# Kernel tuning notes

Measured on AMD Instinct MI355X. Metric: run time of the kernel, lower is better.

Reference implementation:

```python
import math
import jax
import jax.numpy as jnp
from jax import lax
import numpy as np

D_MODEL = 1024
BATCH = 2
SEQ = 8192
DEPTH = 2

GRID_W = 64
CTX_LEN = 256

HY_W = 512
SHORT_K = 3
FILT_BANDS = 16
FILT_EMB = 1 + 2 * FILT_BANDS
FILT_W = 64
DECAY_TARGET = 1e-2
FAST_DECAY_PCT = 0.3
SLOW_DECAY_PCT = 1.5

MLA_HEADS = 8
MLA_NOPE = 64
MLA_ROPE = 32
MLA_V = 64
MLA_QK = MLA_NOPE + MLA_ROPE
MLA_Q_RANK = 256
MLA_KV_RANK = 128

SWA_HEADS = 8
SWA_KV_HEADS = 2
SWA_HD = 64
WINDOW = 128

N_BRANCH = 3
QBLOCK = 128
ROPE_BASE = 10000.0
EPS = 1e-6
NEG = -1e30
ALPHA = (2 * DEPTH) ** 0.25
BETA = (8 * DEPTH) ** -0.25

COLS = (3 * HY_W, HY_W,
        MLA_Q_RANK, MLA_KV_RANK, MLA_ROPE, MLA_HEADS * MLA_V,
        SWA_HEADS * SWA_HD, SWA_KV_HEADS * SWA_HD, SWA_KV_HEADS * SWA_HD, SWA_HEADS * SWA_HD,
        N_BRANCH * D_MODEL)
SPLITS = tuple(int(s) for s in np.cumsum(COLS)[:-1])
P_TOTAL = int(sum(COLS))


def _layer_norm(x, g=None, b=None):
    xf = x.astype(jnp.float32)
    mu = jnp.mean(xf, -1, keepdims=True)
    var = jnp.mean(jnp.square(xf - mu), -1, keepdims=True)
    y = (xf - mu) * lax.rsqrt(var + EPS)
    if g is not None:
        y = y * g.astype(jnp.float32) + b.astype(jnp.float32)
    return y.astype(x.dtype)


def _rms_norm(x, g):
    xf = x.astype(jnp.float32)
    y = xf * lax.rsqrt(jnp.mean(jnp.square(xf), -1, keepdims=True) + EPS) * g.astype(jnp.float32)
    return y.astype(x.dtype)


def _split_heads(t, h):
    return t.reshape(t.shape[:-1] + (h, t.shape[-1] // h))


def _rope_1d(x, pos):
    half = x.shape[-1] // 2
    inv = ROPE_BASE ** (-jnp.arange(half, dtype=jnp.float32) / half)
    ang = pos.astype(jnp.float32)[:, None] * inv[None, :]
    cos = jnp.cos(ang)[:, None, :]
    sin = jnp.sin(ang)[:, None, :]
    xf = x.astype(jnp.float32)
    x1, x2 = xf[..., :half], xf[..., half:]
    return jnp.concatenate([x1 * cos - x2 * sin, x1 * sin + x2 * cos], -1).astype(x.dtype)


def _rope_2d(x, rows, cols):
    h = x.shape[-1] // 2
    return jnp.concatenate([_rope_1d(x[..., :h], rows), _rope_1d(x[..., h:], cols)], -1)


def _short_conv(x, w, b):
    L = x.shape[1]
    pad = SHORT_K // 2
    xp = jnp.pad(x, ((0, 0), (pad, pad), (0, 0)))
    y = b
    for k in range(SHORT_K):
        y = y + xp[:, k:k + L] * w[k]
    return y


def _hyena_filters(L, p):
    t = jnp.linspace(0.0, 1.0, L, dtype=jnp.float32)[:, None]
    w = 2.0 * math.pi * jnp.arange(L, dtype=jnp.float32) / L
    f = jnp.linspace(1e-4, FILT_BANDS - 1, FILT_BANDS, dtype=jnp.float32)
    ang = w[:, None] * f[None, :]
    z = jnp.concatenate([t, jnp.cos(ang), -jnp.sin(ang)], -1)
    fr = p['filt_freq'].astype(jnp.float32)
    h = jnp.sin(fr * (z @ p['filt_w1'].astype(jnp.float32) + p['filt_b1'].astype(jnp.float32)))
    h = jnp.sin(fr * (h @ p['filt_w2'].astype(jnp.float32) + p['filt_b2'].astype(jnp.float32)))
    h = jnp.sin(fr * (h @ p['filt_w3'].astype(jnp.float32) + p['filt_b3'].astype(jnp.float32)))
    h = h @ p['filt_w_out'].astype(jnp.float32)
    min_decay = math.log(DECAY_TARGET) / SLOW_DECAY_PCT
    max_decay = math.log(DECAY_TARGET) / FAST_DECAY_PCT
    deltas = jnp.linspace(min_decay, max_decay, HY_W, dtype=jnp.float32)
    decay = jnp.exp(-t * jnp.abs(deltas)[None, :])
    h = h.reshape(L, 2, HY_W) * decay[:, None, :]
    return h[:, 0], h[:, 1]


def _bidir_long_conv(u, h_fwd, h_bwd, skip):
    L = u.shape[1]
    n = 2 * L
    k_full = jnp.concatenate([h_fwd, jnp.zeros((1, HY_W), jnp.float32), h_bwd[1:][::-1]], 0)
    uf = u.astype(jnp.float32)
    y = jnp.fft.irfft(jnp.fft.rfft(uf, n=n, axis=1) * jnp.fft.rfft(k_full, n=n, axis=0)[None], n=n, axis=1)[:, :L]
    return (y + uf * skip.astype(jnp.float32)).astype(u.dtype)


def _hyena_mixer(xv, p):
    L = xv.shape[1]
    z = _short_conv(xv, p['hy_conv_w'], p['hy_conv_b'])
    x0, x1, v = jnp.split(z, 3, axis=-1)
    h_fwd, h_bwd = _hyena_filters(L, p)
    return _bidir_long_conv(v * x1, h_fwd, h_bwd, p['hy_skip']) * x0


def _mla_q(cq, p, rows, cols):
    q = _split_heads(_rms_norm(cq, p['mla_q_norm']) @ p['mla_w_uq'], MLA_HEADS)
    q_nope, q_rope = q[..., :MLA_NOPE], q[..., MLA_NOPE:]
    if rows is not None:
        q_rope = _rope_2d(q_rope, rows, cols)
    return jnp.concatenate([q_nope, q_rope], -1)


def _mla_kv(ckv, kr, p, rows, cols):
    kv = _split_heads(_rms_norm(ckv, p['mla_kv_norm']) @ p['mla_w_ukv'], MLA_HEADS)
    k_nope, v = kv[..., :MLA_NOPE], kv[..., MLA_NOPE:]
    kr = kr[..., None, :]
    if rows is not None:
        kr = _rope_2d(kr, rows, cols)
    k = jnp.concatenate([k_nope, jnp.broadcast_to(kr, k_nope.shape[:-1] + (MLA_ROPE,))], -1)
    return k, v


def _dense_attention(q, k, v, scale):
    s = jnp.einsum('bqhd,bkhd->bhqk', q, k).astype(jnp.float32) * scale
    pr = jax.nn.softmax(s, -1).astype(v.dtype)
    return jnp.einsum('bhqk,bkhd->bqhd', pr, v)


def _block_dense_attention(q, k, v, scale):
    B, S, H, Dq = q.shape
    nb = S // QBLOCK
    qb = jnp.swapaxes(q.reshape(B, nb, QBLOCK, H, Dq), 0, 1)
    o = lax.map(lambda qi: _dense_attention(qi, k, v, scale), qb)
    return jnp.swapaxes(o, 0, 1).reshape(B, S, H * v.shape[-1])


def _swa_latent(q, k, v, kc, vc, sink):
    B, S, H, Dh = q.shape
    G = k.shape[2]
    R = H // G
    W = WINDOW
    nb = S // W
    Lc = kc.shape[1]
    scale = Dh ** -0.5
    qb = jnp.swapaxes(q.reshape(B, nb, W, G, R, Dh), 0, 1)
    pad = ((0, 0), (W, W), (0, 0), (0, 0))
    kp = jnp.pad(k, pad)
    vp = jnp.pad(v, pad)
    band = jnp.abs(W + jnp.arange(W)[:, None] - jnp.arange(3 * W)[None, :]) <= W
    sink_l = jnp.broadcast_to(sink.astype(jnp.float32).reshape(G, R)[None, :, :, None, None], (B, G, R, W, 1))

    def block(args):
        i, qi = args
        kw = lax.dynamic_slice_in_dim(kp, i * W, 3 * W, axis=1)
        vw = lax.dynamic_slice_in_dim(vp, i * W, 3 * W, axis=1)
        kpos = (i - 1) * W + jnp.arange(3 * W)
        valid = band & ((kpos >= 0) & (kpos < S))[None, :]
        s_w = jnp.einsum('bqgrd,bkgd->bgrqk', qi, kw).astype(jnp.float32) * scale
        s_w = jnp.where(valid, s_w, NEG)
        s_c = jnp.einsum('bqgrd,bkgd->bgrqk', qi, kc).astype(jnp.float32) * scale
        pr = jax.nn.softmax(jnp.concatenate([sink_l, s_c, s_w], -1), -1).astype(v.dtype)
        return (jnp.einsum('bgrqk,bkgd->bqgrd', pr[..., 1:1 + Lc], vc)
                + jnp.einsum('bgrqk,bkgd->bqgrd', pr[..., 1 + Lc:], vw))

    o = lax.map(block, (jnp.arange(nb), qb))
    return jnp.swapaxes(o, 0, 1).reshape(B, S, H * Dh)


def _swa_context(q, kc, vc, sink):
    B, Lc, H, Dh = q.shape
    G = kc.shape[2]
    R = H // G
    qg = q.reshape(B, Lc, G, R, Dh)
    s = jnp.einsum('bqgrd,bkgd->bgrqk', qg, kc).astype(jnp.float32) * (Dh ** -0.5)
    s_sink = jnp.broadcast_to(sink.astype(jnp.float32).reshape(G, R)[None, :, :, None, None], (B, G, R, Lc, 1))
    pr = jax.nn.softmax(jnp.concatenate([s_sink, s], -1), -1).astype(vc.dtype)
    return jnp.einsum('bgrqk,bkgd->bqgrd', pr[..., 1:], vc).reshape(B, Lc, H * Dh)


def _merge(y_hy, y_mla, y_swa, g, p):
    g_hy, g_mla, g_swa = jnp.split(g, N_BRANCH, axis=-1)
    m = (jax.nn.sigmoid(g_hy) * (y_hy @ p['w_proj_hy'])
         + jax.nn.sigmoid(g_mla) * (y_mla @ p['w_proj_mla'])
         + jax.nn.sigmoid(g_swa) * (y_swa @ p['w_proj_swa']))
    return m @ p['w_out']


def _modulate(x, mod):
    shift, scale, gate = jnp.split(mod, 3, axis=-1)
    return _layer_norm(x) * (1.0 + scale) + shift, gate


def _trunk_layer(xl, xc, c, c_ctx, rows, cols, p, ctx_out):
    B, Lc = xc.shape[0], xc.shape[1]
    mod_l = (jax.nn.silu(c) @ p['w_ada'] + p['b_ada'])[:, None, :]
    mod_c = jax.nn.silu(c_ctx) @ p['w_ada'] + p['b_ada']
    ul, gate_l = _modulate(xl, mod_l)
    uc, gate_c = _modulate(xc, mod_c)
    (hy_l, hyg_l, cq_l, ckv_l, kr_l, mlag_l, sq_l, sk_l, sv_l, swag_l, mg_l) = jnp.split(ul @ p['w_in'], SPLITS, axis=-1)
    (hy_c, hyg_c, cq_c, ckv_c, kr_c, mlag_c, sq_c, sk_c, sv_c, swag_c, mg_c) = jnp.split(uc @ p['w_in'], SPLITS, axis=-1)

    k_mc, v_mc = _mla_kv(ckv_c, kr_c, p, None, None)
    k_sc = _split_heads(sk_c, SWA_KV_HEADS)
    v_sc = _split_heads(sv_c, SWA_KV_HEADS)

    y_hy = _hyena_mixer(hy_l, p) * jax.nn.silu(hyg_l)
    q_ml = _mla_q(cq_l, p, rows, cols)
    k_ml, v_ml = _mla_kv(ckv_l, kr_l, p, rows, cols)
    y_mla = _block_dense_attention(q_ml, jnp.concatenate([k_mc, k_ml], 1), jnp.concatenate([v_mc, v_ml], 1),
                                   MLA_QK ** -0.5) * jax.nn.silu(mlag_l)
    q_sl = _rope_2d(_split_heads(sq_l, SWA_HEADS), rows, cols)
    k_sl = _rope_2d(_split_heads(sk_l, SWA_KV_HEADS), rows, cols)
    v_sl = _split_heads(sv_l, SWA_KV_HEADS)
    y_swa = _swa_latent(q_sl, k_sl, v_sl, k_sc, v_sc, p['swa_sink']) * jax.nn.silu(swag_l)
    xl_new = _layer_norm(ALPHA * xl + gate_l * _merge(y_hy, y_mla, y_swa, mg_l, p), p['ln_g'], p['ln_b'])
    if not ctx_out:
        return xl_new, xc

    yc_hy = _hyena_mixer(hy_c, p) * jax.nn.silu(hyg_c)
    q_mc = _mla_q(cq_c, p, None, None)
    yc_mla = _dense_attention(q_mc, k_mc, v_mc, MLA_QK ** -0.5).reshape(B, Lc, MLA_HEADS * MLA_V) * jax.nn.silu(mlag_c)
    yc_swa = _swa_context(_split_heads(sq_c, SWA_HEADS), k_sc, v_sc, p['swa_sink']) * jax.nn.silu(swag_c)
    xc_new = _layer_norm(ALPHA * xc + gate_c * _merge(yc_hy, yc_mla, yc_swa, mg_c, p), p['ln_g'], p['ln_b'])
    return xl_new, xc_new


def setup_inputs(seed: int = 0) -> dict:
# ... rest of the reference not shown
```

## Files before the change

kernel.hip:

```cpp
#include <hip/hip_runtime.h>
#include <hip/hip_cooperative_groups.h>
#include <stdint.h>
#include <stdio.h>
#include <string.h>
namespace cg = cooperative_groups;

#ifndef MULTI_LAUNCH
#define MULTI_LAUNCH 0
#endif

typedef __attribute__((ext_vector_type(8))) short bf16x8;
typedef __attribute__((ext_vector_type(16))) float f32x16;
typedef unsigned short bf16_t;
typedef __attribute__((ext_vector_type(4))) unsigned u32x4;
#define MKFRAG(a, b, c, d) __builtin_bit_cast(bf16x8, (u32x4){(a), (b), (c), (d)})
#define DI __device__ __forceinline__
#define MFMA(a, b, c) __builtin_amdgcn_mfma_f32_32x32x16_bf16((a), (b), (c), 0, 0, 0)

constexpr int S_LAT = 8192, LC = 256, DM = 1024;
constexpr int R_LAT = 16384, R_CTX = 512, R_ALL = 16896;
constexpr int NKEY = 8448;
constexpr int N1 = 4352;
constexpr int NWIN = 7424;
constexpr int P_TOTAL = 7328;

constexpr size_t SZ_U = (size_t)R_ALL * 1024 * 2;
constexpr size_t SZ_HY = (size_t)R_ALL * 1536 * 2;
constexpr size_t OFF_U = 0;
constexpr size_t OFF_HY = OFF_U + SZ_U;
constexpr size_t OFF_QN = OFF_HY;
constexpr size_t OFF_QR = OFF_QN + (size_t)R_ALL * 512 * 2;
constexpr size_t OFF_KN = OFF_QR + (size_t)R_ALL * 256 * 2;
constexpr size_t OFF_M = OFF_HY;
constexpr size_t OFF_GATE = OFF_HY + SZ_HY;
constexpr size_t OFF_CQ = OFF_GATE + SZ_HY;
constexpr size_t OFF_CKV = OFF_CQ + (size_t)R_ALL * 256 * 2;
constexpr size_t OFF_KR = OFF_CKV + (size_t)R_ALL * 128 * 2;
constexpr size_t OFF_SQ = OFF_KR + (size_t)R_ALL * 32 * 2;
constexpr size_t OFF_SK = OFF_SQ + (size_t)R_ALL * 512 * 2;
constexpr size_t OFF_SVT = OFF_SK + (size_t)R_ALL * 128 * 2;
constexpr size_t OFF_VTM = OFF_SVT + (size_t)2 * 2 * 64 * NKEY * 2;
constexpr size_t OFF_UT = OFF_VTM + (size_t)2 * 8 * 64 * NKEY * 2;
constexpr size_t OFF_UC = OFF_UT + (size_t)512 * 16384 * 2;
constexpr size_t OFF_W = OFF_UC + (size_t)512 * 512 * 4;
constexpr size_t WOFF_IN = 0;
constexpr size_t WOFF_UQ = WOFF_IN + (size_t)NWIN * 1024 * 2;
constexpr size_t WOFF_UKV = WOFF_UQ + (size_t)768 * 256 * 2;
constexpr size_t WOFF_P = WOFF_UKV + (size_t)1024 * 128 * 2;
constexpr size_t WOFF_OUT = WOFF_P + (size_t)3 * 1024 * 512 * 2;
constexpr size_t SZ_W = WOFF_OUT + (size_t)1024 * 1024 * 2;
constexpr size_t OFF_FG = OFF_W + SZ_W;
constexpr size_t OFF_FC = OFF_FG + (size_t)512 * 16384 * 2;
constexpr size_t OFF_MOD = OFF_FC + (size_t)512 * 512 * 4;
constexpr size_t OFF_ZC = OFF_MOD + (size_t)2 * 3 * 3072 * 4;
constexpr size_t OFF_CTR = OFF_ZC + (size_t)512 * 1024 * 4;
constexpr size_t OFF_BAR = OFF_CTR + 256;
constexpr size_t OFF_SGC = OFF_BAR + 16384;
constexpr size_t WS_TOTAL = OFF_SGC + (size_t)R_CTX * 3072 * 2;
static_assert(WS_TOTAL <= (size_t)256 * 1024 * 1024, "workspace too large");
static_assert(OFF_KN + (size_t)R_ALL * 512 * 2 <= OFF_GATE, "alias overflow");

struct P {
  const float *x, *c, *ctx, *c_ctx, *w_ada, *b_ada, *w_in, *hy_conv_w, *hy_conv_b;
  const float *fw1, *fb1, *fw2, *fb2, *fw3, *fb3, *ffreq, *fwout, *hy_skip;
  const float *q_norm, *w_uq, *kv_norm, *w_ukv, *sink, *wp_hy, *wp_mla, *wp_swa, *w_out, *ln_g, *ln_b;
  float* out;
  char* ws;
  int phase_lo, phase_hi;
};

DI int tidx() { int t = __builtin_amdgcn_workitem_id_x(); asm volatile("" : "+v"(t)); return t; }
DI float bf2f(unsigned short v) { return __uint_as_float(((unsigned)v) << 16); }
DI float bflo(unsigned v) { return __uint_as_float(v << 16); }
DI float bfhi(unsigned v) { return __uint_as_float(v & 0xffff0000u); }
typedef float f32x2_t __attribute__((ext_vector_type(2)));
typedef __bf16 bf16x2_t __attribute__((ext_vector_type(2)));
DI unsigned pk2(float lo, float hi) {
  f32x2_t v = {lo, hi};
  bf16x2_t b = __builtin_convertvector(v, bf16x2_t);
  return __builtin_bit_cast(unsigned, b);
}
DI unsigned short f2bf(float v) { return (unsigned short)(pk2(v, 0.f) & 0xffffu); }
DI float silu_f(float v) { return v / (1.f + __expf(-v)); }
DI float sigm_f(float v) { return 1.f / (1.f + __expf(-v)); }
DI float wave_sum(float v) {
#pragma unroll
  for (int o = 32; o >= 1; o >>= 1) v += __shfl_xor(v, o);
  return v;
}

#define GL1(V, PTR, LD, KT, P) V = *(const uint4*)((PTR) + (size_t)(rw + 32 * (P)) * (LD) + (KT) * 64 + c8 * 8)
#define G_LOAD(S, KT)                                                                     \
  GL1(S##w0, Wt, ldw, KT, 0); GL1(S##w1, Wt, ldw, KT, 1); GL1(S##w2, Wt, ldw, KT, 2); GL1(S##w3, Wt, ldw, KT, 3); \
  GL1(S##x0, X, ldx, KT, 0);  GL1(S##x1, X, ldx, KT, 1);  GL1(S##x2, X, ldx, KT, 2);  GL1(S##x3, X, ldx, KT, 3)
#define GS1(V, BASE, P) *(uint4*)((BASE) + (rw + 32 * (P)) * 72 + (c8 << 3)) = V
#define G_STORE(S, BUF)                                                                   \
  GS1(S##w0, sW + (BUF) * 9216, 0); GS1(S##w1, sW + (BUF) * 9216, 1); GS1(S##w2, sW + (BUF) * 9216, 2); GS1(S##w3, sW + (BUF) * 9216, 3); \
  GS1(S##x0, sX + (BUF) * 9216, 0); GS1(S##x1, sX + (BUF) * 9216, 1); GS1(S##x2, sX + (BUF) * 9216, 2); GS1(S##x3, sX + (BUF) * 9216, 3)
DI void g_compute(const bf16_t* cw, const bf16_t* cx, f32x16 (&acc)[2][2]) {
  __builtin_amdgcn_s_setprio(1);
#pragma unroll
  for (int ks = 0; ks < 4; ++ks) {
    bf16x8 a[2], b[2];
#pragma unroll
    for (int i = 0; i < 2; ++i) {
      a[i] = *(const bf16x8*)(cw + i * 32 * 72 + ks * 16);
      b[i] = *(const bf16x8*)(cx + i * 32 * 72 + ks * 16);
    }
#pragma unroll
    for (int i = 0; i < 2; ++i)
#pragma unroll
      for (int j = 0; j < 2; ++j) acc[i][j] = MFMA(a[i], b[j], acc[i][j]);
  }
  __builtin_amdgcn_s_setprio(0);
}

template <bool TWO = false>
DI void gemm_core(const bf16_t* __restrict__ Wt, int ldw, const bf16_t* __restrict__ X, int ldx, int K,
                  f32x16 (&acc)[2][2], unsigned char* smem) {
  const int tid = tidx();
  const int lane = tid & 63, wave = tid >> 6;
  const int r = lane & 31, h = lane >> 5;
  const int wn = wave & 1, wm = wave >> 1;
  const int c8 = tid & 7, rw = tid >> 3;
  bf16_t* sW = (bf16_t*)smem;
  bf16_t* sX = (bf16_t*)(smem + 36864);
  const bf16_t* cw = sW + (wn * 64 + r) * 72 + h * 8;
  const bf16_t* cx = sX + (wm * 64 + r) * 72 + h * 8;
  if constexpr (TWO) {
  uint4 ew0, ew1, ew2, ew3, ex0, ex1, ex2, ex3, ow0, ow1, ow2, ow3, ox0, ox1, ox2, ox3;
  const int nk = K >> 6;
  G_LOAD(e, 0);
  G_LOAD(o, 1);
  __syncthreads();
  G_STORE(e, 0);
  if (nk > 2) { G_LOAD(e, 2); }
  __syncthreads();
  for (int kt = 0; kt < nk; kt += 2) {
    g_compute(cw, cx, acc);
    G_STORE(o, 1);
    if (kt + 3 < nk) { G_LOAD(o, kt + 3); }
    __syncthreads();
    g_compute(cw + 9216, cx + 9216, acc);
    if (kt + 2 < nk) {
      G_STORE(e, 0);
      if (kt + 4 < nk) { G_LOAD(e, kt + 4); }
    }
    __syncthreads();
  }
  } else {
  uint4 ew0, ew1, ew2, ew3, ex0, ex1, ex2, ex3;
  const int nk = K >> 6;
  {
    uint4 ow0, ow1, ow2, ow3, ox0, ox1, ox2, ox3;
    G_LOAD(e, 0);
    G_LOAD(o, 1);
    __syncthreads();
    G_STORE(e, 0);
    if (nk > 2) { G_LOAD(e, 2); }
    __syncthreads();
    G_STORE(o, 1);
    g_compute(cw, cx, acc);
    __syncthreads();
  }
#pragma unroll 1
  for (int kt = 1; kt < nk; ++kt) {
    const int cur = kt & 1;
    if (kt + 1 < nk) { G_STORE(e, cur ^ 1); }
    if (kt + 2 < nk) { G_LOAD(e, kt + 2); }
    g_compute(cw + cur * 9216, cx + cur * 9216, acc);
    __syncthreads();
  }
  }
}

DI void zero_acc(f32x16 (&acc)[2][2]) {
#pragma unroll
  for (int i = 0; i < 2; ++i)
#pragma unroll
    for (int j = 0; j < 2; ++j)
#pragma unroll
      for (int k = 0; k < 16; ++k) acc[i][j][k] = 0.f;
}

#define XB_TMO      128
#define XB_XCNT(j)  (256  + 64 * (j))
#define XB_XSUB(j)  (1280 + 64 * (j))
#define XB_XGEN(j)  (2304 + 64 * (j))
#define XB_TOP      3328
#define XB_TOPGEN   3392
#define XCD_BAR_WORDS 3456
#define XB_SPIN_CAP (1u << 18)
#define LAS __attribute__((address_space(3)))

__device__ __forceinline__ unsigned xb_ld(unsigned* p)              { return __hip_atomic_load(p, __ATOMIC_RELAXED, __HIP_MEMORY_SCOPE_AGENT); }
__device__ __forceinline__ unsigned xb_add(unsigned* p, unsigned v) { return __hip_atomic_fetch_add(p, v, __ATOMIC_RELAXED, __HIP_MEMORY_SCOPE_AGENT); }
__device__ __forceinline__ unsigned xb_xcc_id() { return (unsigned)__builtin_amdgcn_s_getreg((3 << 11) | 20) & 0xFu; }
#define XB_SPIN(cond, bar) do { unsigned _sp = 0; while (cond) { __builtin_amdgcn_s_sleep(1); \
    if ((++_sp & 255u) == 0u) { if (xb_ld(&(bar)[XB_TMO])) break; if (_sp > XB_SPIN_CAP) { atomicAdd(&(bar)[XB_TMO], 1u); break; } } } } while (0)

struct XcdBarrier {
    unsigned* bar; unsigned x;
    volatile LAS unsigned* st;
};

__device__ __forceinline__ XcdBarrier xcd_barrier_post(unsigned* bar, volatile LAS unsigned* st) {
    XcdBarrier b; b.bar = bar; b.x = xb_xcc_id(); b.st = st;
    if (threadIdx.x == 0) (void)xb_add(&bar[XB_XCNT(b.x)], 1u);
    return b;
}
__device__ __forceinline__ void xcd_barrier_complete(unsigned* bar, unsigned x, unsigned& nloc, unsigned& nx) {
    const unsigned G = gridDim.x * gridDim.y * gridDim.z;
    unsigned sum, cnt, mine, sp = 0u;
    for (;;) {
        sum = 0u; cnt = 0u; mine = 0u;
#pragma unroll
        for (unsigned j = 0; j < 16; ++j) { const unsigned c = xb_ld(&bar[XB_XCNT(j)]); sum += c; cnt += (c > 0u) ? 1u : 0u; mine = (j == x) ? c : mine; }
        if (sum == G) break;
        __builtin_amdgcn_s_sleep(1);
        if ((++sp & 255u) == 0u) { if (xb_ld(&bar[XB_TMO])) break; if (sp > XB_SPIN_CAP) { atomicAdd(&bar[XB_TMO], 1u); break; } }
    }
    nloc = mine > 0u ? mine : 1u; nx = cnt > 0u ? cnt : 1u;
}

__device__ __forceinline__ void xcd_barrier(const XcdBarrier& b) {
    asm volatile("s_waitcnt vmcnt(0)" ::: "memory");
    __syncthreads();
    if (threadIdx.x == 0) {
        unsigned* bar = b.bar;
        __builtin_amdgcn_s_waitcnt(0);
        unsigned nloc = b.st[0], nx = b.st[1];
        if (nloc == 0u) { xcd_barrier_complete(bar, b.x, nloc, nx); b.st[0] = nloc; b.st[1] = nx; }
        const unsigned old = xb_add(&bar[XB_XSUB(b.x)], 1u);
        const unsigned gen = old / nloc;
        if (old + 1u == (gen + 1u) * nloc) {
            __builtin_amdgcn_fence(__ATOMIC_RELEASE, "agent");
            asm volatile("s_waitcnt vmcnt(0)" ::: "memory");
            const unsigned og = xb_add(&bar[XB_TOP], 1u);
            const unsigned tg = og / nx;
            if (og + 1u == (tg + 1u) * nx) xb_add(&bar[XB_TOPGEN], 1u);
            else XB_SPIN(xb_ld(&bar[XB_TOPGEN]) == tg, bar);
            __builtin_amdgcn_fence(__ATOMIC_ACQUIRE, "agent");
            xb_add(&bar[XB_XGEN(b.x)], 1u);
            asm volatile("s_waitcnt vmcnt(0)" ::: "memory");
        } else {
            XB_SPIN(xb_ld(&bar[XB_XGEN(b.x)]) == gen, bar);
            __builtin_amdgcn_fence(__ATOMIC_ACQUIRE, "agent");
            asm volatile("s_waitcnt vmcnt(0)" ::: "memory");
        }
    }
    __syncthreads();
}


DI void grid_bar(unsigned* bar, unsigned target) {
  __syncthreads();
  if (tidx() == 0) {
    __threadfence();
    __hip_atomic_fetch_add(bar, 1u, __ATOMIC_RELAXED, __HIP_MEMORY_SCOPE_AGENT);
    while (__hip_atomic_load(bar, __ATOMIC_RELAXED, __HIP_MEMORY_SCOPE_AGENT) < target) __builtin_amdgcn_s_sleep(1);
    __threadfence();
  }
  __syncthreads();
}
DI int xcd_item(int k) {
  int nb = gridDim.x, b = blockIdx.x;
  return k * nb + (b & 7) * (nb >> 3) + (b >> 3);
}

struct RowInfo { int isctx, b, prow, pcol, kidx; };
DI RowInfo row_info(int m) {
  RowInfo ri;
  if (m < R_LAT) {
    int t = m & (S_LAT - 1);
    ri.isctx = 0; ri.b = m >> 13; ri.prow = t >> 6; ri.pcol = t & 63; ri.kidx = LC + t;
  } else {
    int i = m - R_LAT;
    ri.isctx = 1; ri.b = i >> 8; ri.prow = 0; ri.pcol = 0; ri.kidx = i & 255;
  }
  return ri;
}

DI void phase_mod(const P& p, unsigned char* smem) {
  float* red = (float*)smem;
  float* sc = (float*)(smem + 4096);
  float* mod = (float*)(p.ws + OFF_MOD);
  const int t = tidx();
  if (blockIdx.x < 192) {
    for (int i = t; i < 3072; i += 256) {
      float v = (i < 2048) ? p.c[i] : p.c_ctx[i - 2048];
      sc[i] = silu_f(v);
    }
    __syncthreads();
  }
  for (int item = blockIdx.x; item < 192; item += gridDim.x) {
    int l = item / 96, j0 = (item % 96) * 32;
    int col = j0 + (t & 31), kq = t >> 5;
    const float* w = p.w_ada + (size_t)l * 1024 * 3072;
    float a0 = 0.f, a1 = 0.f, a2 = 0.f;
#pragma unroll 1
    for (int k0 = kq * 128; k0 < kq * 128 + 128; k0 += 32) {
      float wr[32];
#pragma unroll
      for (int k = 0; k < 32; ++k) wr[k] = w[(size_t)(k0 + k) * 3072 + col];
#pragma unroll
      for (int k = 0; k < 32; ++k) {
        a0 += sc[k0 + k] * wr[k];
        a1 += sc[1024 + k0 + k] * wr[k];
        a2 += sc[2048 + k0 + k] * wr[k];
      }
    }
    __syncthreads();
    red[(0 * 8 + kq) * 32 + (t & 31)] = a0;
    red[(1 * 8 + kq) * 32 + (t & 31)] = a1;
    red[(2 * 8 + kq) * 32 + (t & 31)] = a2;
    __syncthreads();
    if (t < 96) {
      int v = t >> 5, cc = t & 31;
      float s = 0.f;
#pragma unroll
      for (int q = 0; q < 8; ++q) s += red[(v * 8 + q) * 32 + cc];
      mod[(size_t)(l * 3 + v) * 3072 + j0 + cc] = s + p.b_ada[(size_t)l * 3072 + j0 + cc];
    }
    asm volatile("s_waitcnt vmcnt(0)" ::: "memory");
    __syncthreads();
    if (t == 0) {
      __builtin_amdgcn_fence(__ATOMIC_RELEASE, "agent");
      asm volatile("s_waitcnt vmcnt(0)" ::: "memory");
      __hip_atomic_fetch_add((unsigned*)(p.ws + OFF_CTR) + 16, 1u, __ATOMIC_RELAXED, __HIP_MEMORY_SCOPE_AGENT);
    }
  }
}

DI void convert_tile(const float* __restrict__ src, int ldsrc, int c0, int ncols, int K, bf16_t* __restrict__ dst,
                     const float* __restrict__ kscale, int it, unsigned char* smem) {
  float* tile = (float*)smem;
  const int t = tidx();
  const int tx = t & 15, ty = t >> 4;
  const int wn = t >> 2, wk = (t & 3) * 16;
  const int tk = K >> 6;
  int k0 = (it % tk) * 64, n0 = (it / tk) * 64;
  float4 v[4];
  bool okl = (n0 + 4 * tx) < ncols;
#pragma unroll
  for (int i = 0; i < 4; ++i) {
    int kk = ty + 16 * i;
    v[i] = okl ? *(const float4*)(src + (size_t)(k0 + kk) * ldsrc + c0 + n0 + 4 * tx) : make_float4(0.f, 0.f, 0.f, 0.f);
    if (kscale) { float sc = kscale[k0 + kk]; v[i].x *= sc; v[i].y *= sc; v[i].z *= sc; v[i].w *= sc; }
  }
  __syncthreads();
#pragma unroll
  for (int i = 0; i < 4; ++i) {
    int kk = ty + 16 * i;
    tile[kk * 65 + 4 * tx + 0] = v[i].x;
    tile[kk * 65 + 4 * tx + 1] = v[i].y;
    tile[kk * 65 + 4 * tx + 2] = v[i].z;
    tile[kk * 65 + 4 * tx + 3] = v[i].w;
  }
  __syncthreads();
  if (n0 + wn < ncols) {
    unsigned o[8];
#pragma unroll
    for (int j = 0; j < 8; ++j) o[j] = pk2(tile[(wk + 2 * j) * 65 + wn], tile[(wk + 2 * j + 1) * 65 + wn]);
    uint4* d = (uint4*)(dst + (size_t)(n0 + wn) * K + k0 + wk);
    d[0] = make_uint4(o[0], o[1], o[2], o[3]);
    d[1] = make_uint4(o[4], o[5], o[6], o[7]);
  }
}

struct CJob { int src, ld, c0, ncols, K; unsigned dst; int sc; };
#define WIN_E(r) ((unsigned)(WOFF_IN / 2) + (unsigned)(r) * 1024u)
#define WUQ_E(r) ((unsigned)(WOFF_UQ / 2) + (unsigned)(r) * 256u)
__device__ const CJob cjobs[32] = {
    {0, P_TOTAL, 0, 1536, 1024, WIN_E(0), 0},       {0, P_TOTAL, 1536, 512, 1024, WIN_E(1536), 0},
    {0, P_TOTAL, 2464, 512, 1024, WIN_E(2048), 0},  {0, P_TOTAL, 3744, 512, 1024, WIN_E(2560), 0},
    {0, P_TOTAL, 2048, 256, 1024, WIN_E(3072), 0},  {0, P_TOTAL, 2304, 128, 1024, WIN_E(3328), 0},
    {0, P_TOTAL, 2976, 512, 1024, WIN_E(3456), 0},  {0, P_TOTAL, 3488, 128, 1024, WIN_E(3968), 0},
    {0, P_TOTAL, 3616, 128, 1024, WIN_E(4096), 0},  {0, P_TOTAL, 2432, 32, 1024, WIN_E(4224), 0},
    {0, P_TOTAL, 4256, 3072, 1024, WIN_E(4352), 0},
    {1, 768, 0, 64, 256, WUQ_E(0), 1},     {1, 768, 64, 32, 256, WUQ_E(512), 1},
    {1, 768, 96, 64, 256, WUQ_E(64), 1},   {1, 768, 160, 32, 256, WUQ_E(544), 1},
    {1, 768, 192, 64, 256, WUQ_E(128), 1}, {1, 768, 256, 32, 256, WUQ_E(576), 1},
    {1, 768, 288, 64, 256, WUQ_E(192), 1}, {1, 768, 352, 32, 256, WUQ_E(608), 1},
    {1, 768, 384, 64, 256, WUQ_E(256), 1}, {1, 768, 448, 32, 256, WUQ_E(640), 1},
    {1, 768, 480, 64, 256, WUQ_E(320), 1}, {1, 768, 544, 32, 256, WUQ_E(672), 1},
    {1, 768, 576, 64, 256, WUQ_E(384), 1}, {1, 768, 640, 32, 256, WUQ_E(704), 1},
    {1, 768, 672, 64, 256, WUQ_E(448), 1}, {1, 768, 736, 32, 256, WUQ_E(736), 1},
    {2, 1024, 0, 1024, 128, (unsigned)(WOFF_UKV / 2), 2},
    {3, 1024, 0, 1024, 512, (unsigned)(WOFF_P / 2), 0},
    {4, 1024, 0, 1024, 512, (unsigned)(WOFF_P / 2) + 1024u * 512u, 0},
    {5, 1024, 0, 1024, 512, (unsigned)(WOFF_P / 2) + 2u * 1024u * 512u, 0},
    {6, 1024, 0, 1024, 1024, (unsigned)(WOFF_OUT / 2), 0}};

DI void phase_convert(const P& p, int l, unsigned char* smem) {
  bf16_t* W = (bf16_t*)(p.ws + OFF_W);
  for (int i = blockIdx.x * 256 + tidx(); i < 96 * 1024 / 2; i += gridDim.x * 256)
    ((unsigned*)(W + WOFF_IN / 2 + (size_t)4256 * 1024))[i] = 0u;
  int g = blockIdx.x;
  int base = 0;
#pragma unroll 1
  for (int j = 0; j < 32; ++j) {
    CJob jb = cjobs[j];
    int nt = (jb.K >> 6) * ((jb.ncols + 63) >> 6);
    const float* src;
    switch (jb.src) {
      case 0: src = p.w_in + (size_t)l * 1024 * P_TOTAL; break;
      case 1: src = p.w_uq + (size_t)l * 256 * 768; break;
      case 2: src = p.w_ukv + (size_t)l * 128 * 1024; break;
      case 3: src = p.wp_hy + (size_t)l * 512 * 1024; break;
      case 4: src = p.wp_mla + (size_t)l * 512 * 1024; break;
      case 5: src = p.wp_swa + (size_t)l * 512 * 1024; break;
      default: src = p.w_out + (size_t)l * 1024 * 1024; break;
    }
    const float* sc = jb.sc == 1 ? p.q_norm + (size_t)l * 256 : (jb.sc == 2 ? p.kv_norm + (size_t)l * 128 : nullptr);
    while (g < base + nt) {
      convert_tile(src, jb.ld, jb.c0, jb.ncols, jb.K, W + jb.dst, sc, g - base, smem);
      g += gridDim.x;
    }
    base += nt;
  }
}

DI void filter_item(const P& p, int l, int L, int p0, bool isctx, unsigned char* smem) {
  float* zf = (float*)smem;
  float* ha = zf + 16 * 33;
  float* hb = ha + 16 * 64;
  const int t = tidx();
  const float* w1 = p.fw1 + (size_t)l * 33 * 64;
  const float* b1 = p.fb1 + l * 64;
  const float* w2 = p.fw2 + (size_t)l * 64 * 64;
  const float* b2 = p.fb2 + l * 64;
  const float* w3 = p.fw3 + (size_t)l * 64 * 64;
  const float* b3 = p.fb3 + l * 64;
  const float* fr = p.ffreq + l * 64;
  const float* wo = p.fwout + (size_t)l * 64 * 1024;
  __syncthreads();
  for (int i = t; i < 16 * 33; i += 256) {
    int pos = i / 33, f = i % 33;
    int pp = p0 + pos;
    float tt = (float)pp / (float)(L - 1);
    float wv = 6.283185307179586f * (float)pp / (float)L;
    float val;
    if (f == 0) val = tt;
    else {
      int j = (f - 1) & 15;
      float fq = 1e-4f + (float)j * ((15.f - 1e-4f) / 15.f);
      float ang = wv * fq;
      val = (f <= 16) ? __cosf(ang) : -__sinf(ang);
    }
    zf[pos * 33 + f] = val;
  }
  __syncthreads();
  const int unit = t & 63;
  const float fru = fr[unit];
  {
    float s4[4];
#pragma unroll
    for (int i = 0; i < 4; ++i) s4[i] = b1[unit];
#pragma unroll 1
    for (int f0 = 0; f0 < 33; f0 += 11) {
      float wr[11];
#pragma unroll
      for (int f = 0; f < 11; ++f) wr[f] = w1[(f0 + f) * 64 + unit];
#pragma unroll
      for (int f = 0; f < 11; ++f) {
#pragma unroll
        for (int i = 0; i < 4; ++i) s4[i] += zf[((t >> 6) + 4 * i) * 33 + f0 + f] * wr[f];
      }
    }
#pragma unroll
    for (int i = 0; i < 4; ++i) ha[((t >> 6) + 4 * i) * 64 + unit] = __sinf(fru * s4[i]);
  }
  __syncthreads();
  {
    float s4[4];
#pragma unroll
    for (int i = 0; i < 4; ++i) s4[i] = b2[unit];
#pragma unroll 1
    for (int f0 = 0; f0 < 64; f0 += 16) {
      float wr[16];
#pragma unroll
      for (int f = 0; f < 16; ++f) wr[f] = w2[(f0 + f) * 64 + unit];
#pragma unroll
      for (int f = 0; f < 16; ++f) {
#pragma unroll
        for (int i = 0; i < 4; ++i) s4[i] += ha[((t >> 6) + 4 * i) * 64 + f0 + f] * wr[f];
      }
    }
#pragma unroll
    for (int i = 0; i < 4; ++i) hb[((t >> 6) + 4 * i) * 64 + unit] = __sinf(fru * s4[i]);
  }
  __syncthreads();
  {
    float s4[4];
#pragma unroll
    for (int i = 0; i < 4; ++i) s4[i] = b3[unit];
#pragma unroll 1
    for (int f0 = 0; f0 < 64; f0 += 16) {
      float wr[16];
#pragma unroll
      for (int f = 0; f < 16; ++f) wr[f] = w3[(f0 + f) * 64 + unit];
#pragma unroll
      for (int f = 0; f < 16; ++f) {
#pragma unroll
        for (int i = 0; i < 4; ++i) s4[i] += hb[((t >> 6) + 4 * i) * 64 + f0 + f] * wr[f];
      }
    }
#pragma unroll
    for (int i = 0; i < 4; ++i) ha[unit * 16 + ((t >> 6) + 4 * i)] = __sinf(fru * s4[i]);
  }
  __syncthreads();
  const float min_decay = -3.0701134573253945f, max_decay = -15.350567286626973f;
  bf16_t* Fg = (bf16_t*)(p.ws + OFF_FG);
  float* Fc = (float*)(p.ws + OFF_FC);
  float* T = (float*)(smem + 12288);
#pragma unroll 1
  for (int dir = 0; dir < 2; ++dir) {
#pragma unroll 1
    for (int qq = 0; qq < 2; ++qq) {
      int ch = t + 256 * qq;
      int col = dir * 512 + ch;
      float acc[16];
#pragma unroll
      for (int i = 0; i < 16; ++i) acc[i] = 0.f;
#pragma unroll 1
      for (int k0 = 0; k0 < 64; k0 += 16) {
        float wr[16];
#pragma unroll
        for (int k = 0; k < 16; ++k) wr[k] = wo[(k0 + k) * 1024 + col];
#pragma unroll
        for (int k = 0; k < 16; ++k) {
#pragma unroll
          for (int i = 0; i < 16; ++i) acc[i] += ha[(k0 + k) * 16 + i] * wr[k];
        }
      }
      float delta = fabsf(min_decay + (max_decay - min_decay) * ((float)ch / 511.f));
      float skip = p.hy_skip[l * 512 + ch];
#pragma unroll
      for (int i = 0; i < 16; ++i) {
        int pp = p0 + i;
        float tt = (float)pp / (float)(L - 1);
        float v = acc[i] * __expf(-tt * delta);
        if (dir == 0 && pp == 0) v += skip;
        T[ch * 17 + i] = v;
      }
    }
    __syncthreads();
    for (int idx = t; idx < 8192; idx += 256) {
      int ch = idx >> 4, i = idx & 15;
      int pp = p0 + i;
      float v = T[ch * 17 + i];
      if (!isctx) {
        if (dir == 0) Fg[(size_t)ch * 16384 + (8192 - pp)] = f2bf(v);
        else if (pp == 0) Fg[(size_t)ch * 16384] = 0;
        else Fg[(size_t)ch * 16384 + 8192 + pp] = f2bf(v);
      } else {
        if (dir == 0) Fc[(size_t)(255 + pp) * 512 + ch] = v;
        else if (pp > 0) Fc[(size_t)(255 - pp) * 512 + ch] = v;
      }
    }
    __syncthreads();
  }
}

DI void ln_modulate_store(const float4 (&v)[4], const float* __restrict__ modv, bf16_t* __restrict__ urow, int lane) {
  float s = 0.f;
#pragma unroll
  for (int i = 0; i < 4; ++i) s += v[i].x + v[i].y + v[i].z + v[i].w;
  float mean = wave_sum(s) * (1.f / 1024.f);
  float q = 0.f;
#pragma unroll
  for (int i = 0; i < 4; ++i) {
    float a = v[i].x - mean, b = v[i].y - mean, c = v[i].z - mean, d = v[i].w - mean;
    q += a * a + b * b + c * c + d * d;
  }
  float rstd = rsqrtf(wave_sum(q) * (1.f / 1024.f) + 1e-6f);
#pragma unroll
  for (int i = 0; i < 4; ++i) {
    int col = 4 * lane + 256 * i;
    float4 sh = *(const float4*)(modv + col);
    float4 sc = *(const float4*)(modv + 1024 + col);
    float y0 = (v[i].x - mean) * rstd * (1.f + sc.x) + sh.x;
    float y1 = (v[i].y - mean) * rstd * (1.f + sc.y) + sh.y;
    float y2 = (v[i].z - mean) * rstd * (1.f + sc.z) + sh.z;
    float y3 = (v[i].w - mean) * rstd * (1.f + sc.w) + sh.w;
    uint2 o;
    o.x = pk2(y0, y1);
    o.y = pk2(y2, y3);
    *(uint2*)(urow + col) = o;
  }
}

DI void phase_ln0(const P& p) {
  const int lane = tidx() & 63, w = tidx() >> 6;
  bf16_t* U = (bf16_t*)(p.ws + OFF_U);
  const float* mod = (const float*)(p.ws + OFF_MOD);
  for (int item = blockIdx.x; item < R_ALL / 4; item += gridDim.x) {
    int row = item * 4 + w;
    const float* src = row < R_LAT ? p.x + (size_t)row * 1024 : p.ctx + (size_t)(row - R_LAT) * 1024;
    int v = row < R_LAT ? (row >> 13) : 2;
    float4 x[4];
#pragma unroll
    for (int i = 0; i < 4; ++i) x[i] = *(const float4*)(src + 4 * lane + 256 * i);
    ln_modulate_store(x, mod + (size_t)v * 3072, U + (size_t)row * 1024, lane);
  }
}

DI void phase_lnG(const P& p, int l) {
  const int lane = tidx() & 63, w = tidx() >> 6;
  bf16_t* U = (bf16_t*)(p.ws + OFF_U);
  const float* mod = (const float*)(p.ws + OFF_MOD) + (size_t)(l + 1) * 3 * 3072;
  const float* lg = p.ln_g + l * 1024;
  const float* lb = p.ln_b + l * 1024;
  float* zc = (float*)(p.ws + OFF_ZC);
  const int nrows = (l == 0) ? R_ALL : R_LAT;
  for (int item = blockIdx.x; item < nrows / 4; item += gridDim.x) {
    int row = item * 4 + w;
    float* src = row < R_LAT ? p.out + (size_t)row * 1024 : zc + (size_t)(row - R_LAT) * 1024;
    float4 x[4];
    float s = 0.f;
#pragma unroll
    for (int i = 0; i < 4; ++i) {
      x[i] = *(const float4*)(src + 4 * lane + 256 * i);
      s += x[i].x + x[i].y + x[i].z + x[i].w;
    }
    float mean = wave_sum(s) * (1.f / 1024.f);
    float q = 0.f;
#pragma unroll
    for (int i = 0; i < 4; ++i) {
      float a = x[i].x - mean, b = x[i].y - mean, c = x[i].z - mean, d = x[i].w - mean;
      q += a * a + b * b + c * c + d * d;
    }
    float rstd = rsqrtf(wave_sum(q) * (1.f / 1024.f) + 1e-6f);
// ... 517 lines not shown
  const bf16_t* SQ = (const bf16_t*)(p.ws + OFF_SQ);
  bf16_t* GT = (bf16_t*)(p.ws + OFF_GATE);
  const int lane = tidx() & 63, wave = tidx() >> 6;
  const int r = lane & 31, h = lane >> 5;
  const int g = hd >> 2;
  const bf16_t* ka = (const bf16_t*)(p.ws + OFF_SK) + g * 64;
  const bf16_t* vt = (const bf16_t*)(p.ws + OFF_SVT) + (size_t)(b * 2 + g) * 64 * NKEY;
  int qpos = qb * 128 + wave * 32 + r;
  int qrow = (ctxq ? R_LAT + b * LC : b * S_LAT) + qpos;
  bf16x8 qf[4];
#pragma unroll
  for (int ks = 0; ks < 4; ++ks) qf[ks] = *(const bf16x8*)(SQ + (size_t)qrow * 512 + hd * 64 + ks * 16 + 8 * h);
  const int ctxrow0 = R_LAT + b * LC, latrow0 = b * S_LAT;
  int wlo = (qb - 1) * 128; if (wlo < 0) wlo = 0;
  int whi = (qb + 2) * 128; if (whi > S_LAT) whi = S_LAT;
  int nt = ctxq ? 4 : 4 + (whi - wlo) / 64;
  float sk = p.sink[l_ * 8 + hd] * 1.4426950408889634f;
  f32x16 o[2];
  float l;
  attn_block<64, true>(ka, 128, nullptr, vt, qf, nt, ctxrow0, latrow0, wlo, qpos, sk, (h == 0) ? 1.f : 0.f, o, l, smem);
  if (!dry || p.phase_lo < 0) attn_finish(o, l, GT + (size_t)qrow * 1536 + 1024 + hd * 64);
}

DI void hyena_item(const P& p, int c, unsigned char* smem, bool dry = false) {
  const bf16_t* Fg = (const bf16_t*)(p.ws + OFF_FG) + (size_t)c * 16384;
  const bf16_t* UT = (const bf16_t*)(p.ws + OFF_UT) + (size_t)c * 16384;
  bf16_t* GT = (bf16_t*)(p.ws + OFF_GATE);
  const int t = tidx();
  const int lane = t & 63, wave = t >> 6;
  const int r = lane & 31, h = lane >> 5;
  const unsigned* F32 = (const unsigned*)smem;
  unsigned char* Ub = smem + 32768;
  __syncthreads();
#pragma unroll
  for (int i = 0; i < 8; ++i) {
    int idx = t + 256 * i;
    *(uint4*)(smem + idx * 16) = *(const uint4*)(Fg + idx * 8);
    int bb = idx >> 10, j = (idx >> 3) & 127, ch = idx & 7;
    uint4 v = *(const uint4*)(UT + idx * 8);
    *(uint4*)(Ub + bb * 16512 + j * 128 + ((ch ^ ((j >> 1) & 7)) << 4)) = v;
  }
  if (t < 16) *(uint4*)(Ub + (t >> 3) * 16512 + 128 * 128 + (t & 7) * 16) = make_uint4(0u, 0u, 0u, 0u);
  __syncthreads();
  const int ibase = 32 * wave;
  f32x16 acc[2][2];
  zero_acc(acc);
#define HY_FRAG(DST, Q)                                                                              \
  {                                                                                                  \
    int z0_ = 8192 - 16 * (Q) - r + 8 * h;                                                           \
    int dw_ = z0_ >> 1;                                                                              \
    unsigned x0_ = F32[dw_], x1_ = F32[dw_ + 1], x2_ = F32[dw_ + 2], x3_ = F32[dw_ + 3], x4_ = F32[dw_ + 4]; \
    DST = MKFRAG(__builtin_amdgcn_alignbit(x1_, x0_, sh), __builtin_amdgcn_alignbit(x2_, x1_, sh),    \
                 __builtin_amdgcn_alignbit(x3_, x2_, sh), __builtin_amdgcn_alignbit(x4_, x3_, sh));   \
  }
  const unsigned sh = (unsigned)((r & 1) * 16);
  bf16x8 f0, f1, f2, f3, f4, f5;
  {
    const int d0 = ibase - 127;
    HY_FRAG(f4, 4 * d0 - 3);
    HY_FRAG(f5, 4 * d0 - 2);
  }
#pragma unroll 1
  for (int d = ibase - 127; d <= ibase + 31; ++d) {
    f0 = f4; f1 = f5;
    HY_FRAG(f2, 4 * d - 1);
    HY_FRAG(f3, 4 * d);
    HY_FRAG(f4, 4 * d + 1);
    HY_FRAG(f5, 4 * d + 2);
    int j = ibase - d + r;
    int jc = ((unsigned)j < 128u) ? j : 128;
    const unsigned char* ub = Ub + jc * 128;
    const int sw = (jc >> 1) & 7;
#pragma unroll
    for (int bt = 0; bt < 2; ++bt) {
      const unsigned char* ubb = ub + bt * 16512;
      bf16x8 b0 = *(const bf16x8*)(ubb + (((0 + h) ^ sw) << 4));
      bf16x8 b1 = *(const bf16x8*)(ubb + (((2 + h) ^ sw) << 4));
      bf16x8 b2 = *(const bf16x8*)(ubb + (((4 + h) ^ sw) << 4));
      bf16x8 b3 = *(const bf16x8*)(ubb + (((6 + h) ^ sw) << 4));
      acc[0][bt] = MFMA(f3, b0, acc[0][bt]); acc[1][bt] = MFMA(f5, b0, acc[1][bt]);
      acc[0][bt] = MFMA(f2, b1, acc[0][bt]); acc[1][bt] = MFMA(f4, b1, acc[1][bt]);
      acc[0][bt] = MFMA(f1, b2, acc[0][bt]); acc[1][bt] = MFMA(f3, b2, acc[1][bt]);
      acc[0][bt] = MFMA(f0, b3, acc[0][bt]); acc[1][bt] = MFMA(f2, b3, acc[1][bt]);
    }
  }
  if (!dry || p.phase_lo < 0)
#pragma unroll
  for (int mi = 0; mi < 2; ++mi)
#pragma unroll
    for (int bt = 0; bt < 2; ++bt) {
      int i = ibase + r;
      bf16_t gvals[16];
#pragma unroll
      for (int reg = 0; reg < 16; ++reg) {
        int a2 = 32 * mi + (reg & 3) + 8 * (reg >> 2) + 4 * h;
        size_t grow = (size_t)bt * 8192 + 64 * i + a2;
        gvals[reg] = GT[grow * 1536 + c];
      }
#pragma unroll
      for (int reg = 0; reg < 16; ++reg) {
        int a2 = 32 * mi + (reg & 3) + 8 * (reg >> 2) + 4 * h;
        size_t grow = (size_t)bt * 8192 + 64 * i + a2;
        GT[grow * 1536 + c] = f2bf(bf2f(gvals[reg]) * acc[mi][bt][reg]);
      }
    }
}

DI void hyena_ctx_item(const P& p, int item) {
  const float* __restrict__ Fc = (const float*)(p.ws + OFF_FC);
  const float* __restrict__ UC = (const float*)(p.ws + OFF_UC);
  bf16_t* GT = (bf16_t*)(p.ws + OFF_GATE);
  const int t = tidx();
  int r0 = item * 8;
  int b = r0 >> 8, t0 = r0 & 255;
  for (int hc = 0; hc < 2; ++hc) {
    int c = hc * 256 + t;
    float acc[8], win[8];
#pragma unroll
    for (int i = 0; i < 8; ++i) { acc[i] = 0.f; win[i] = Fc[(size_t)(255 + t0 + i) * 512 + c]; }
#pragma unroll 8
    for (int s = 0; s < 256; ++s) {
      float u = UC[(size_t)(b * 256 + s) * 512 + c];
#pragma unroll
      for (int i = 0; i < 8; ++i) acc[i] += win[i] * u;
#pragma unroll
      for (int i = 7; i > 0; --i) win[i] = win[i - 1];
      int nidx = 255 + t0 - s - 1;
      win[0] = (nidx >= 0) ? Fc[(size_t)nidx * 512 + c] : 0.f;
    }
#pragma unroll
    for (int i = 0; i < 8; ++i) {
      bf16_t* q = GT + (size_t)(R_LAT + r0 + i) * 1536 + c;
      *q = f2bf(bf2f(*q) * acc[i]);
    }
  }
}

DI void phase_mixers(const P& p, int l, unsigned char* smem, int* s_item) {
  unsigned* ctr = (unsigned*)(p.ws + OFF_CTR) + l;
  const int n_mla = 1024, n_hy = 512, n_swa = 1024;
  const int n_cm = (l == 0) ? 32 : 0, n_cs = (l == 0) ? 32 : 0, n_ch = (l == 0) ? 64 : 0;
  const int c0 = n_ch, c1 = c0 + n_cm, c2 = c1 + n_cs;
  const int e0 = c2 + n_mla, e1 = e0 + n_hy, e2 = e1 + n_swa;
  for (;;) {
    __syncthreads();
    if (tidx() == 0) *s_item = (int)atomicAdd(ctr, 1u);
    __syncthreads();
    int item = *s_item;
    if (item >= e2) break;
    if (item < c0) {
      hyena_ctx_item(p, item);
    } else if (item < c1) {
      int it = item - c0;
      mla_item(p, it >> 4, (it >> 1) & 7, it & 1, true, smem);
    } else if (item < c2) {
      int it = item - c1;
      swa_item(p, l, it >> 4, (it >> 1) & 7, it & 1, true, smem);
    } else if (item < e0) {
      int it = item - c2;
      mla_item(p, it >> 9, (it >> 6) & 7, it & 63, false, smem);
    } else if (item < e1) {
      hyena_item(p, item - e0, smem);
    } else {
      int it = item - e1;
      swa_item(p, l, it >> 9, (it >> 6) & 7, it & 63, false, smem);
    }
  }
}

DI void phase_mixers_dry(const P& p, int l, unsigned char* smem, int kind) {
  if (kind == 1) {
    for (int item = blockIdx.x; item < 1024; item += gridDim.x) mla_item(p, item >> 9, (item >> 6) & 7, item & 63, false, smem, true);
  } else if (kind == 2) {
    for (int item = blockIdx.x; item < 512; item += gridDim.x) hyena_item(p, item, smem, true);
  } else {
    for (int item = blockIdx.x; item < 1024; item += gridDim.x) swa_item(p, l, item >> 9, (item >> 6) & 7, item & 63, false, smem, true);
  }
}

DI void phase_merge(const P& p, int l, unsigned char* smem) {
  const bf16_t* U = (const bf16_t*)(p.ws + OFF_U);
  const bf16_t* Wmg = (const bf16_t*)(p.ws + OFF_W + WOFF_IN) + (size_t)N1 * 1024;
  const bf16_t* Wp = (const bf16_t*)(p.ws + OFF_W + WOFF_P);
  const bf16_t* Y = (const bf16_t*)(p.ws + OFF_GATE);
  bf16_t* M = (bf16_t*)(p.ws + OFF_M);
  const int lane = tidx() & 63, wave = tidx() >> 6;
  const int r = lane & 31, h = lane >> 5, wn = wave & 1, wm = wave >> 1;
  const int nm = (l == 0) ? R_ALL / 128 : R_LAT / 128;
  const int spx = gridDim.x >> 3;
  const int xcd = blockIdx.x & 7, slot = blockIdx.x >> 3;
  const int pair = xcd & 3, mhalf = xcd >> 2, nmh = (R_LAT / 128) >> 1;
  const bf16_t* SGC = (const bf16_t*)(p.ws + OFF_SGC);
  const int nctx = (l == 0) ? 4 : 0;
  const int nlat = nmh * 2;
  for (int k = 0; k * spx < nlat + nctx + spx - 1; ++k) {
    int j = k * spx + slot;
    int jj = j;
    bool isc = false;
    if (jj >= nlat) {
      int base = ((nlat + spx - 1) / spx) * spx;
      if (j < base || j >= base + nctx) continue;
      jj = j - base;
      isc = true;
    }
    int mtile, ntile;
    if (!isc) { mtile = mhalf * nmh + (jj >> 1); ntile = 2 * pair + (jj & 1); }
    else { mtile = R_LAT / 128 + 2 * mhalf + (jj >> 1); ntile = 2 * pair + (jj & 1); }
    unsigned msum[2][2][8];
#pragma unroll
    for (int i = 0; i < 2; ++i)
#pragma unroll
      for (int j = 0; j < 2; ++j)
#pragma unroll
        for (int k = 0; k < 8; ++k) msum[i][j][k] = 0u;
#pragma unroll 1
    for (int br = 0; br < 3; ++br) {
      f32x16 acc[2][2];
      unsigned sg[2][2][8];
      if (!isc) {
        zero_acc(acc);
        gemm_core(Wmg + (size_t)(br * 1024 + ntile * 128) * 1024, 1024, U + (size_t)mtile * 128 * 1024, 1024, 1024, acc, smem);
#pragma unroll
        for (int i = 0; i < 2; ++i)
#pragma unroll
          for (int j = 0; j < 2; ++j)
#pragma unroll
            for (int k = 0; k < 8; ++k) sg[i][j][k] = pk2(sigm_f(acc[i][j][2 * k]), sigm_f(acc[i][j][2 * k + 1]));
      } else {
#pragma unroll
        for (int i = 0; i < 2; ++i)
#pragma unroll
          for (int j = 0; j < 2; ++j) {
            int mrow = mtile * 128 + wm * 64 + j * 32 + r - R_LAT;
            const bf16_t* gp = SGC + (size_t)mrow * 3072 + br * 1024 + ntile * 128 + wn * 64 + i * 32 + 4 * h;
#pragma unroll
            for (int g = 0; g < 4; ++g) {
              uint2 v = *(const uint2*)(gp + 8 * g);
              sg[i][j][2 * g] = v.x;
              sg[i][j][2 * g + 1] = v.y;
            }
          }
      }
      zero_acc(acc);
      gemm_core(Wp + (size_t)(br * 1024 + ntile * 128) * 512, 512, Y + (size_t)mtile * 128 * 1536 + br * 512, 1536, 512, acc, smem);
#pragma unroll
      for (int i = 0; i < 2; ++i)
#pragma unroll
        for (int j = 0; j < 2; ++j)
#pragma unroll
          for (int k = 0; k < 8; ++k) {
            float lo = bflo(msum[i][j][k]) + bflo(sg[i][j][k]) * acc[i][j][2 * k];
            float hi = bfhi(msum[i][j][k]) + bfhi(sg[i][j][k]) * acc[i][j][2 * k + 1];
            msum[i][j][k] = pk2(lo, hi);
          }
    }
#pragma unroll
    for (int mt = 0; mt < 2; ++mt) {
      int m = mtile * 128 + wm * 64 + mt * 32 + r;
#pragma unroll
      for (int nt = 0; nt < 2; ++nt) {
        int n = ntile * 128 + wn * 64 + nt * 32 + 4 * h;
#pragma unroll
        for (int g = 0; g < 4; ++g) {
          uint2 o = {msum[nt][mt][2 * g], msum[nt][mt][2 * g + 1]};
          *(uint2*)(M + (size_t)m * 1024 + n + 8 * g) = o;
        }
      }
    }
  }
}

DI void phase_out(const P& p, int l, unsigned char* smem) {
  const bf16_t* M = (const bf16_t*)(p.ws + OFF_M);
  const bf16_t* Wo = (const bf16_t*)(p.ws + OFF_W + WOFF_OUT);
  const float* mod = (const float*)(p.ws + OFF_MOD) + (size_t)l * 3 * 3072;
  float* zc = (float*)(p.ws + OFF_ZC);
  const int lane = tidx() & 63, wave = tidx() >> 6;
  const int r = lane & 31, h = lane >> 5, wn = wave & 1, wm = wave >> 1;
  const int nm = (l == 0) ? R_ALL / 128 : R_LAT / 128;
  const float ALPHA = 1.4142135623730951f;
  for (int k = 0; k * (int)gridDim.x < nm * 8; ++k) {
    int item = xcd_item(k);
    if (item >= nm * 8) continue;
    int mtile = item >> 3, ntile = item & 7;
    f32x16 acc[2][2];
    zero_acc(acc);
    gemm_core<true>(Wo + (size_t)ntile * 128 * 1024, 1024, M + (size_t)mtile * 128 * 1024, 1024, 1024, acc, smem);
#pragma unroll
    for (int mt = 0; mt < 2; ++mt) {
      int m = mtile * 128 + wm * 64 + mt * 32 + r;
      const float* xin;
      float* dst;
      int v;
      if (m < R_LAT) {
        xin = (l == 0 ? p.x : p.out) + (size_t)m * 1024;
        dst = p.out + (size_t)m * 1024;
        v = m >> 13;
      } else {
        xin = p.ctx + (size_t)(m - R_LAT) * 1024;
        dst = zc + (size_t)(m - R_LAT) * 1024;
        v = 2;
      }
      const float* gate = mod + (size_t)v * 3072 + 2048;
#pragma unroll
      for (int nt = 0; nt < 2; ++nt) {
        int n = ntile * 128 + wn * 64 + nt * 32 + 4 * h;
#pragma unroll
        for (int g = 0; g < 4; ++g) {
          f32x16& a = acc[nt][mt];
          float4 xv = *(const float4*)(xin + n + 8 * g);
          float4 gv = *(const float4*)(gate + n + 8 * g);
          float4 o;
          o.x = ALPHA * xv.x + gv.x * a[4 * g];
          o.y = ALPHA * xv.y + gv.y * a[4 * g + 1];
          o.z = ALPHA * xv.z + gv.z * a[4 * g + 2];
          o.w = ALPHA * xv.w + gv.w * a[4 * g + 3];
          *(float4*)(dst + n + 8 * g) = o;
        }
      }
    }
  }
}

DI void phase_prep(const P& p, int l, unsigned char* smem) {
  if (blockIdx.x == 0 && tidx() == 0) ((unsigned*)(p.ws + OFF_CTR))[l] = 0u;
  const int nlat = S_LAT / 16, nctx = (l == 0) ? LC / 16 : 0;
  for (int item = blockIdx.x; item < nlat; item += gridDim.x) filter_item(p, l, S_LAT, item * 16, false, smem);
  for (int item = (int)gridDim.x - 1 - (int)blockIdx.x; item < nctx; item += gridDim.x) filter_item(p, l, LC, item * 16, true, smem);
  phase_convert(p, l, smem);
}

constexpr int NPHASE = 17;

__global__ void __launch_bounds__(256, 2) mega(P p) {
  __shared__ __attribute__((aligned(16))) unsigned char smem[73728];
  __shared__ float rs[128];
  __shared__ int s_item;
  cg::grid_group grid = cg::this_grid();
  if (p.phase_lo < 0) grid.sync();
  __shared__ uint4 xb_words;
  if (threadIdx.x == 0) xb_words = make_uint4(0u, 0u, 0u, 0u);
  __syncthreads();
  XcdBarrier xb = xcd_barrier_post((unsigned*)(p.ws + OFF_BAR), (volatile LAS unsigned*)&xb_words);
  for (int ph = p.phase_lo; ph < p.phase_hi; ++ph) {
#ifndef PH_MASK
#define PH_MASK 0x1ff
#endif
    if (ph == 0) {
      if (PH_MASK & 0x100) {
        phase_mod(p, smem);
        phase_prep(p, 0, smem);
        if (tidx() == 0) {
          unsigned* cp = (unsigned*)(p.ws + OFF_CTR) + 16;
          unsigned spins = 0;
          while (__hip_atomic_load(cp, __ATOMIC_RELAXED, __HIP_MEMORY_SCOPE_AGENT) < 192u && ++spins < (1u << 24)) __builtin_amdgcn_s_sleep(2);
          __builtin_amdgcn_fence(__ATOMIC_ACQUIRE, "agent");
          asm volatile("s_waitcnt vmcnt(0)" ::: "memory");
        }
        __syncthreads();
        phase_ln0(p);
      }
    } else {
      int l = (ph - 1) >> 3, sub = (ph - 1) & 7;
      switch (sub) {
#ifndef EXP
#define EXP 0
#endif
        case 0: break;
        case 1: if (PH_MASK & 2) { phase_gemm1(p, l, smem); } break;
        case 2: if (PH_MASK & 4) { phase_hyprep(p, l, smem);  } break;
        case 3: if (PH_MASK & 8) { phase_upproj(p, l, smem, rs); } break;
        case 4: if (PH_MASK & 16) { phase_mixers(p, l, smem, &s_item); } break;
        case 5: if (PH_MASK & 32) { phase_merge(p, l, smem); } break;
        case 6: if (PH_MASK & 64) { phase_out(p, l, smem); } break;
        case 7: if (PH_MASK & 128) { phase_lnG(p, l); if (l == 0) phase_prep(p, 1, smem); } break;
      }
    }
    if (ph + 1 < p.phase_hi && ph != 9 && ph != 1) { xcd_barrier(xb); }
  }
}

extern "C" void kernel_launch(void* const* d_in, const int* in_sizes, int n_in, void* d_out, int out_size, void* d_ws,
                              size_t ws_size, hipStream_t stream) {
  static int grid_blocks = 0;
  if (!grid_blocks) {
    int dev = 0, cus = 0, per_cu = 0;
    hipGetDevice(&dev);
    hipDeviceGetAttribute(&cus, hipDeviceAttributeMultiprocessorCount, dev);
    hipOccupancyMaxActiveBlocksPerMultiprocessor(&per_cu, mega, 256, 0);
    if (per_cu < 1) per_cu = 1;
    if (per_cu > 2) per_cu = 2;
    grid_blocks = cus * per_cu;
  }
  P p;
  memset(&p, 0, sizeof(p));
  const float** f = (const float**)&p;
  for (int i = 0; i < 29; ++i) f[i] = (const float*)d_in[i];
  p.out = (float*)d_out;
  p.ws = (char*)d_ws;
#if MULTI_LAUNCH
  for (int ph = 0; ph < NPHASE; ++ph) {
    p.phase_lo = ph;
    p.phase_hi = ph + 1;
    hipLaunchKernelGGL(mega, dim3(grid_blocks), dim3(256), 0, stream, p);
  }
#else
  p.phase_lo = 0;
  p.phase_hi = NPHASE;
  hipMemsetAsync((char*)d_ws + OFF_CTR, 0, 256 + 16384, stream);
  void* args[] = {&p};
  hipError_t e = hipLaunchCooperativeKernel((void*)mega, dim3(grid_blocks), dim3(256), args, 0, stream);
  if (e != hipSuccess) fprintf(stderr, "cooperative launch failed: %s (grid %d)\n", hipGetErrorString(e), grid_blocks);
#endif
}
```

Baseline: 3.099 ms.

## Replace counter spin-wait with grid barrier before ln0 and batch epilogue loads

Drops the atomic-counter spin-wait that let phase 0 run ln0 right after the modulation blocks finished. ln0 now runs in phase 1 behind a full grid barrier, so phase 0 and phase 1 are no longer fused. Separately, the output-projection epilogue loads all residual and gate vectors up front before computing and storing, giving more memory-level parallelism at the cost of extra registers. The barrier may cost more than the spin-wait it replaces, while the counter atomics and polling are removed.

```diff
diff --git a/kernel.hip b/kernel.hip
--- a/kernel.hip
+++ b/kernel.hip
@@ -322,13 +322,6 @@
       for (int q = 0; q < 8; ++q) s += red[(v * 8 + q) * 32 + cc];
       mod[(size_t)(l * 3 + v) * 3072 + j0 + cc] = s + p.b_ada[(size_t)l * 3072 + j0 + cc];
     }
-    asm volatile("s_waitcnt vmcnt(0)" ::: "memory");
-    __syncthreads();
-    if (t == 0) {
-      __builtin_amdgcn_fence(__ATOMIC_RELEASE, "agent");
-      asm volatile("s_waitcnt vmcnt(0)" ::: "memory");
-      __hip_atomic_fetch_add((unsigned*)(p.ws + OFF_CTR) + 16, 1u, __ATOMIC_RELAXED, __HIP_MEMORY_SCOPE_AGENT);
-    }
   }
 }
 
@@ -1452,19 +1445,27 @@
         v = 2;
       }
       const float* gate = mod + (size_t)v * 3072 + 2048;
+      float4 xv[2][4], gv[2][4];
 #pragma unroll
       for (int nt = 0; nt < 2; ++nt) {
         int n = ntile * 128 + wn * 64 + nt * 32 + 4 * h;
 #pragma unroll
         for (int g = 0; g < 4; ++g) {
+          xv[nt][g] = *(const float4*)(xin + n + 8 * g);
+          gv[nt][g] = *(const float4*)(gate + n + 8 * g);
+        }
+      }
+#pragma unroll
+      for (int nt = 0; nt < 2; ++nt) {
+        int n = ntile * 128 + wn * 64 + nt * 32 + 4 * h;
+#pragma unroll
+        for (int g = 0; g < 4; ++g) {
           f32x16& a = acc[nt][mt];
-          float4 xv = *(const float4*)(xin + n + 8 * g);
-          float4 gv = *(const float4*)(gate + n + 8 * g);
           float4 o;
-          o.x = ALPHA * xv.x + gv.x * a[4 * g];
-          o.y = ALPHA * xv.y + gv.y * a[4 * g + 1];
-          o.z = ALPHA * xv.z + gv.z * a[4 * g + 2];
-          o.w = ALPHA * xv.w + gv.w * a[4 * g + 3];
+          o.x = ALPHA * xv[nt][g].x + gv[nt][g].x * a[4 * g];
+          o.y = ALPHA * xv[nt][g].y + gv[nt][g].y * a[4 * g + 1];
+          o.z = ALPHA * xv[nt][g].z + gv[nt][g].z * a[4 * g + 2];
+          o.w = ALPHA * xv[nt][g].w + gv[nt][g].w * a[4 * g + 3];
           *(float4*)(dst + n + 8 * g) = o;
         }
       }
@@ -1497,26 +1498,14 @@
 #define PH_MASK 0x1ff
 #endif
     if (ph == 0) {
-      if (PH_MASK & 0x100) {
-        phase_mod(p, smem);
-        phase_prep(p, 0, smem);
-        if (tidx() == 0) {
-          unsigned* cp = (unsigned*)(p.ws + OFF_CTR) + 16;
-          unsigned spins = 0;
-          while (__hip_atomic_load(cp, __ATOMIC_RELAXED, __HIP_MEMORY_SCOPE_AGENT) < 192u && ++spins < (1u << 24)) __builtin_amdgcn_s_sleep(2);
-          __builtin_amdgcn_fence(__ATOMIC_ACQUIRE, "agent");
-          asm volatile("s_waitcnt vmcnt(0)" ::: "memory");
-        }
-        __syncthreads();
-        phase_ln0(p);
-      }
+      if (PH_MASK & 0x100) { phase_mod(p, smem); phase_prep(p, 0, smem); }
     } else {
       int l = (ph - 1) >> 3, sub = (ph - 1) & 7;
       switch (sub) {
 #ifndef EXP
 #define EXP 0
 #endif
-        case 0: break;
+        case 0: if (PH_MASK & 1) { if (l == 0) phase_ln0(p); } break;
         case 1: if (PH_MASK & 2) { phase_gemm1(p, l, smem); } break;
         case 2: if (PH_MASK & 4) { phase_hyprep(p, l, smem);  } break;
         case 3: if (PH_MASK & 8) { phase_upproj(p, l, smem, rs); } break;
@@ -1526,7 +1515,7 @@
         case 7: if (PH_MASK & 128) { phase_lnG(p, l); if (l == 0) phase_prep(p, 1, smem); } break;
       }
     }
-    if (ph + 1 < p.phase_hi && ph != 9 && ph != 1) { xcd_barrier(xb); }
+    if (ph + 1 < p.phase_hi && ph != 9) { xcd_barrier(xb); }
   }
 }
 
```

Result: no change. 3.081 ms (-0.6%).
